# Kernel tuning notes

Measured on AMD Instinct MI355X. Metric: run time of the kernel, lower is better.

The kernel has to match this reference:

```python
import jax, jax.numpy as jnp
from jax import lax

D_MODEL = 1024
BATCH = 8
SEQ = 4096
DEPTH = 4

GRID_W = 64
CTX_LEN = 256
N_MIXERS = 3
D_FF = 2816
N_MOD = 9
ALPHA = (2 * DEPTH) ** 0.25
BETA = (8 * DEPTH) ** -0.25
LN_EPS = 1e-5

ML_INNER = 2 * D_MODEL
ML_HEADS = 4
ML_HEAD_DIM = ML_INNER // ML_HEADS
ML_QKV_BLOCK = 4
ML_CHUNK = 64
ML_CONV = 3

AT_HEADS = 16
AT_KV_HEADS = 4
AT_HEAD_DIM = 64
AT_WINDOW = 128
AT_BLOCK = 128
AT_SIDE_BLOCKS = -(-AT_WINDOW // AT_BLOCK)
ROPE_BASE = 10000.0

SC_WIDTH = 3

N_A = (DEPTH + 2) // N_MIXERS
N_B = (DEPTH + 1) // N_MIXERS
N_C = DEPTH // N_MIXERS


def layer_norm(x, g, b):
    xf = x.astype(jnp.float32)
    mu = xf.mean(-1, keepdims=True)
    var = jnp.mean(jnp.square(xf - mu), -1, keepdims=True)
    return ((xf - mu) * lax.rsqrt(var + LN_EPS) * g.astype(jnp.float32) + b.astype(jnp.float32)).astype(x.dtype)


def modulate(s, m, slot):
    return s * (1 + m[..., 3 * slot + 1, :]) + m[..., 3 * slot, :]


def gate_of(m, slot):
    return m[..., 3 * slot + 2, :]


def residual_post_norm(s, y, gate, weight, g, b):
    return layer_norm(ALPHA * s + weight * gate * y, g, b)


def swiglu(u, w_in, w_out):
    g, v = jnp.split(u @ w_in, 2, axis=-1)
    return (jax.nn.silu(g) * v) @ w_out


def dwconv_centred(u, w):
    K, C = w.shape
    return lax.conv_general_dilated(u, w[:, None, :], window_strides=(1,), padding=[(K // 2, K // 2)],
                                    dimension_numbers=('NWC', 'WIO', 'NWC'), feature_group_count=C)


def blockdiag(u, w):
    nblk, bs, _ = w.shape
    return jnp.einsum('blnc,ncd->blnd', u.reshape(u.shape[:2] + (nblk, bs)), w).reshape(u.shape)


def axial_rope(n_tokens, head_dim):
    rows_n = n_tokens // GRID_W
    rows = jnp.repeat(jnp.arange(rows_n), GRID_W).astype(jnp.float32)
    cols = jnp.tile(jnp.arange(GRID_W), rows_n).astype(jnp.float32)
    axis_dim = head_dim // 2
    freqs = ROPE_BASE ** (-jnp.arange(0, axis_dim, 2, dtype=jnp.float32) / axis_dim)
    ang = jnp.concatenate([rows[:, None] * freqs, cols[:, None] * freqs], axis=-1)
    return jnp.cos(ang), jnp.sin(ang)


def apply_rope(x, cos, sin):
    xf = x.astype(jnp.float32).reshape(x.shape[:-1] + (-1, 2))
    x1, x2 = xf[..., 0], xf[..., 1]
    return jnp.stack([x1 * cos - x2 * sin, x1 * sin + x2 * cos], axis=-1).reshape(x.shape).astype(x.dtype)


def sink_attend(q, k, v, mask, sink):
    G, R = q.shape[2], q.shape[3]
    s = jnp.einsum('bqgrd,bkgd->bgrqk', q, k).astype(jnp.float32)
    if mask is not None:
        s = jnp.where(mask, s, -jnp.inf)
    sk = sink.astype(jnp.float32).reshape(1, G, R, 1, 1)
    mx = jnp.maximum(s.max(-1, keepdims=True), sk)
    p = jnp.exp(s - mx)
    den = p.sum(-1, keepdims=True) + jnp.exp(sk - mx)
    return jnp.einsum('bgrqk,bkgd->bqgrd', (p / den).astype(v.dtype), v)


def window_attention(ul, uc, w_qkv, sink, w_o, ctx_out):
    B, S, _ = ul.shape
    Lc = uc.shape[1]
    H, G, d = AT_HEADS, AT_KV_HEADS, AT_HEAD_DIM
    R = H // G
    P = AT_SIDE_BLOCKS * AT_BLOCK
    nb = S // AT_BLOCK
    KW = (2 * AT_SIDE_BLOCKS + 1) * AT_BLOCK

    def proj(u):
        L = u.shape[1]
        q, k, v = jnp.split(u @ w_qkv, [H * d, (H + G) * d], axis=-1)
        return q.reshape(B, L, G, R, d) * d ** -0.5, k.reshape(B, L, G, d), v.reshape(B, L, G, d)

    ql, kl, vl = proj(ul)
    qc, kc, vc = proj(uc)
    cos, sin = axial_rope(S, d)
    ql = apply_rope(ql, cos[:, None, None], sin[:, None, None])
    kl = apply_rope(kl, cos[:, None], sin[:, None])

    def band(a):
        ab = jnp.pad(a, ((0, 0), (P, P), (0, 0), (0, 0))).reshape(B, nb + 2 * AT_SIDE_BLOCKS, AT_BLOCK, G, d)
        win = jnp.concatenate([ab[:, o:o + nb] for o in range(2 * AT_SIDE_BLOCKS + 1)], axis=2)
        return jnp.moveaxis(win, 1, 0)

    qb = jnp.moveaxis(ql.reshape(B, nb, AT_BLOCK, G, R, d), 1, 0)
    q_pos = jnp.arange(nb)[:, None] * AT_BLOCK + jnp.arange(AT_BLOCK)
    k_pos = jnp.arange(nb)[:, None] * AT_BLOCK - P + jnp.arange(KW)
    valid = ((jnp.abs(q_pos[:, :, None] - k_pos[:, None, :]) <= AT_WINDOW)
             & (k_pos >= 0)[:, None, :] & (k_pos < S)[:, None, :])
    mask = jnp.concatenate([valid, jnp.ones((nb, AT_BLOCK, Lc), dtype=bool)], axis=-1)

    def attend_block(args):
        q, kw, vw, m = args
        return sink_attend(q, jnp.concatenate([kw, kc], axis=1), jnp.concatenate([vw, vc], axis=1), m, sink)

    ol = lax.map(attend_block, (qb, band(kl), band(vl), mask))
    yl = jnp.moveaxis(ol, 0, 1).reshape(B, S, H * d) @ w_o
    yc = sink_attend(qc, kc, vc, None, sink).reshape(B, Lc, H * d) @ w_o if ctx_out else None
    return yl, yc


def mlstm_chunked(q, k, v, ig, fg, state):
    B, H, L, dh = q.shape
    T = ML_CHUNK
    nc = L // T
    k = k * dh ** -0.5
    chunk = lambda a: jnp.moveaxis(a.reshape((B, H, nc, T) + a.shape[3:]), 2, 0)
    logf = jax.nn.log_sigmoid(fg)
    causal = jnp.tril(jnp.ones((T, T), dtype=bool))

    def step(carry, inp):
        C, n, m = carry
        qc, kc, vc, ic, lf = inp
        b = jnp.cumsum(lf, axis=-1)
        g = b[..., -1]
        d_intra = jnp.where(causal, b[..., :, None] - b[..., None, :] + ic[..., None, :], -jnp.inf)
        d_inter = b + m[..., None]
        m_t = jnp.maximum(d_inter, d_intra.max(-1))
        w_intra = jnp.einsum('bhtd,bhsd->bhts', qc, kc) * jnp.exp(d_intra - m_t[..., None])
        w_inter = jnp.exp(d_inter - m_t)
        num = jnp.einsum('bhts,bhse->bhte', w_intra, vc) + w_inter[..., None] * jnp.einsum('bhtd,bhde->bhte', qc, C)
        den = w_intra.sum(-1) + w_inter * jnp.einsum('bhtd,bhd->bht', qc, n)
        h = num / jnp.maximum(jnp.abs(den), jnp.exp(-m_t))[..., None]
        a = g[..., None] - b + ic
        m_new = jnp.maximum(g + m, a.max(-1))
        w_s = jnp.exp(a - m_new[..., None])
        decay = jnp.exp(g + m - m_new)
        C = decay[..., None, None] * C + jnp.einsum('bhsd,bhse->bhde', kc * w_s[..., None], vc)
        n = decay[..., None] * n + jnp.einsum('bhs,bhsd->bhd', w_s, kc)
        return (C, n, m_new), h

    state, hs = lax.scan(step, state, (chunk(q), chunk(k), chunk(v), chunk(ig), chunk(logf)))
    return state, jnp.moveaxis(hs, 0, 2).reshape(B, H, L, dh)


def mlstm_mixer(ul, uc, w_up, conv_w, conv_b, w_qkv, w_if, b_if, skip, norm_g, w_down, ctx_out):
    E, H, dh = ML_INNER, ML_HEADS, ML_HEAD_DIM
    B = ul.shape[0]

    def prep(u):
        L = u.shape[1]
        xm, z = jnp.split(u @ w_up, 2, axis=-1)
        xc = jax.nn.silu(dwconv_centred(xm, conv_w) + conv_b)
        q, k, v = blockdiag(xc, w_qkv[0]), blockdiag(xc, w_qkv[1]), blockdiag(xm, w_qkv[2])
        gates = (jnp.einsum('ble,xeg->xbgl', q, w_if[:, :E]) + jnp.einsum('ble,xeg->xbgl', k, w_if[:, E:2 * E])
                 + jnp.einsum('ble,xeg->xbgl', v, w_if[:, 2 * E:])).astype(jnp.float32) \
            + b_if.astype(jnp.float32)[:, None, :, None]
        heads = lambda a: a.reshape(B, L, H, dh).transpose(0, 2, 1, 3).astype(jnp.float32)
        return xc, z, heads(q), heads(k), heads(v), gates

    p_c, p_l = prep(uc), prep(ul)
    zero = (jnp.zeros((B, H, dh, dh), jnp.float32), jnp.zeros((B, H, dh), jnp.float32), jnp.zeros((B, H), jnp.float32))

    def scan_dir(p, direction, state):
        q, k, v, gates = p[2:]
        ig, fg = gates[direction, :, :H], gates[direction, :, H:]
        if direction == 1:
            q, k, v, ig, fg = [jnp.flip(a, axis=2) for a in (q, k, v, ig, fg)]
        state, h = mlstm_chunked(q, k, v, ig, fg, state)
        return state, (jnp.flip(h, axis=2) if direction == 1 else h)

    st_f, hc_f = scan_dir(p_c, 0, zero)
    st_b, hc_b = scan_dir(p_c, 1, zero)
    _, hl_f = scan_dir(p_l, 0, st_f)
    _, hl_b = scan_dir(p_l, 1, st_b)

    def finish(p, h):
        xc, z = p[0], p[1]
        L = xc.shape[1]
        h = jax.nn.sigmoid(z.astype(jnp.float32)).reshape(B, L, H, dh) * h.transpose(0, 2, 1, 3)
        mu = h.mean(-1, keepdims=True)
        var = jnp.mean(jnp.square(h - mu), -1, keepdims=True)
        h = ((h - mu) * lax.rsqrt(var + LN_EPS) * norm_g.astype(jnp.float32).reshape(H, dh)).reshape(B, L, E)
        return (h.astype(xc.dtype) + skip * xc) @ w_down

    return finish(p_l, hl_f + hl_b), (finish(p_c, hc_f + hc_b) if ctx_out else None)


def short_conv_mixer(u, w_in, conv_w, w_out):
    bg, cg, xt = jnp.split(u @ w_in, 3, axis=-1)
    return (bg * dwconv_centred(cg * xt, conv_w)) @ w_out


def setup_inputs(seed: int = 0) -> dict:
    key = jax.random.key(seed)
    ks = jax.random.split(key, 26)
    f32 = jnp.float32
    nrm = lambda k, shape, s: jax.random.normal(k, shape, f32) * s
    D, E, H, F = D_MODEL, ML_INNER, ML_HEADS, D_FF
    at_cols = (AT_HEADS + 2 * AT_KV_HEADS) * AT_HEAD_DIM
    ml_b_if = jnp.concatenate([nrm(ks[15], (N_A, 2, H), 0.1),
                               jnp.linspace(3.0, 6.0, H, dtype=f32) + nrm(ks[16], (N_A, 2, H), 0.1)], axis=-1)
    return {
        'x': nrm(ks[0], (BATCH, SEQ, D), 1.0),
        'c': nrm(ks[1], (BATCH, D), 1.0),
        'ctx': nrm(ks[2], (BATCH, CTX_LEN, D), 1.0),
        'c_ctx': nrm(ks[3], (D,), 1.0),
        'mod_w': nrm(ks[4], (DEPTH, D, N_MOD * D), 0.5 * D ** -0.5),
        'mod_b': nrm(ks[5], (DEPTH, N_MOD * D), 0.02),
        'ln_g': 1.0 + nrm(ks[6], (DEPTH, 3, D), 0.02),
        'ln_b': nrm(ks[7], (DEPTH, 3, D), 0.02),
        'ffn_w_in': nrm(ks[8], (DEPTH, 2, D, 2 * F), D ** -0.5),
        'ffn_w_out': nrm(ks[9], (DEPTH, 2, F, D), BETA * F ** -0.5),
        'ml_w_up': nrm(ks[10], (N_A, D, 2 * E), D ** -0.5),
        'ml_conv_w': nrm(ks[11], (N_A, ML_CONV, E), ML_CONV ** -0.5),
        'ml_conv_b': nrm(ks[12], (N_A, E), 0.02),
        'ml_w_qkv': nrm(ks[13], (N_A, 3, E // ML_QKV_BLOCK, ML_QKV_BLOCK, ML_QKV_BLOCK), ML_QKV_BLOCK ** -0.5),
        'ml_w_if': nrm(ks[14], (N_A, 2, 3 * E, 2 * H), 0.1 * (3 * E) ** -0.5),
        'ml_b_if': ml_b_if,
        'ml_skip': 1.0 + nrm(ks[17], (N_A, E), 0.02),
        'ml_norm_g': 1.0 + nrm(ks[18], (N_A, E), 0.02),
        'ml_w_down': nrm(ks[19], (N_A, E, D), BETA * E ** -0.5),
        'at_w_qkv': nrm(ks[20], (N_B, D, at_cols), D ** -0.5),
# ... rest of the reference not shown
```

## Files before the change

### kernel.hip

```cpp
#include <hip/hip_runtime.h>
#include <hip/hip_cooperative_groups.h>
#include <cstdio>
#include <cstdint>
namespace cg = cooperative_groups;

typedef unsigned short bf16_t;
typedef short bf16x8 __attribute__((ext_vector_type(8)));
typedef short bf16x4 __attribute__((ext_vector_type(4)));
typedef float f32x4 __attribute__((ext_vector_type(4)));
typedef unsigned u32x2 __attribute__((ext_vector_type(2)));
typedef unsigned u32x4 __attribute__((ext_vector_type(4)));

constexpr int D = 1024, NB = 8, SEQ = 4096, LC = 256, DEPTH = 4, FF = 2816, EI = 2048, DH = 512;
constexpr int NLAT = NB * SEQ, NCTX = NB * LC, MROWS = NLAT + NCTX;
constexpr int TOKB = LC + SEQ;
constexpr int NCH = TOKB / 64;
constexpr int GB = 2, NG = NB / GB, RG = GB * TOKB;
constexpr int NSEQ = GB * 8;
constexpr float ALPHA = 1.681792830507429f, LN_EPS = 1e-5f;
constexpr int LDS_BYTES = 144 * 1024;

constexpr size_t al256(size_t x) { return (x + 255) & ~(size_t)255; }
constexpr size_t O_WFI = 0;
constexpr size_t O_WFO = O_WFI + (size_t)8 * 5632 * 1024 * 2;
constexpr size_t O_WUP = O_WFO + (size_t)8 * 1024 * 2816 * 2;
constexpr size_t O_WDN = O_WUP + (size_t)2 * 4096 * 1024 * 2;
constexpr size_t O_WAQ = O_WDN + (size_t)2 * 1024 * 2048 * 2;
constexpr size_t O_WAO = O_WAQ + (size_t)1536 * 1024 * 2;
constexpr size_t O_WSI = O_WAO + (size_t)1024 * 1024 * 2;
constexpr size_t O_WSO = O_WSI + (size_t)3072 * 1024 * 2;
constexpr size_t O_WG = O_WSO + (size_t)1024 * 1024 * 2;
constexpr size_t O_MODT = O_WG + (size_t)2 * 16 * 6144 * 2;
constexpr size_t O_ROPE = O_MODT + (size_t)4 * 9 * 9216 * 4;
constexpr size_t O_HCTX = O_ROPE + (size_t)2 * 4096 * 32 * 4;
constexpr size_t O_U = O_HCTX + (size_t)NCTX * D * 4;
constexpr size_t O_R = O_U + (size_t)MROWS * D * 2;
constexpr size_t O_XZ = O_R;
constexpr size_t O_QK = O_XZ + (size_t)RG * 4096 * 2;
constexpr size_t O_KT = O_QK + (size_t)RG * 4096 * 2;
constexpr size_t O_VT = O_KT + (size_t)GB * EI * TOKB * 2;
constexpr size_t O_SP = O_VT + (size_t)GB * EI * TOKB * 2;
constexpr size_t O_HD = O_SP + (size_t)NSEQ * NCH * 4096 * 2;
constexpr size_t O_FIN = O_HD + (size_t)2 * RG * EI * 2;
constexpr size_t O_GAT = O_FIN + (size_t)RG * EI * 2;
constexpr size_t SZ_ST = (size_t)NSEQ * TOKB * 4;
constexpr size_t O_BL = O_GAT, O_IG = O_BL + SZ_ST, O_WIN = O_IG + SZ_ST, O_FLO = O_WIN + SZ_ST, O_DEN = O_FLO + SZ_ST, O_WSS = O_DEN + SZ_ST;
constexpr size_t O_GC = O_WSS + SZ_ST;
constexpr size_t O_REND_ML = O_GC + (size_t)3 * NSEQ * NCH * 4 + 256;
constexpr size_t O_ACT = O_R;
constexpr size_t O_AKR = O_R + (size_t)MROWS * 3072 * 2;
constexpr size_t O_AVT = O_AKR + (size_t)NB * 4 * TOKB * 64 * 2;
constexpr size_t O_REND_AT = O_AVT + (size_t)NB * 4 * TOKB * 64 * 2;
constexpr size_t O_BAR = (O_REND_ML > O_REND_AT ? O_REND_ML : O_REND_AT);
constexpr size_t WS_END = O_BAR + 3456 * 4 + 256;

struct Params {
  const float* in[25];
  float* out;
  char* ws;
  int nph; int pad0;
  unsigned prog[126];
};

#define GAS __attribute__((address_space(1)))
#define IN(k) ((const float*)(const GAS float*)p.in[(k) + cx.z])
struct Ctx { int tid, bid, nb, z; char* ws; float* out; };
extern __shared__ __attribute__((aligned(16))) char lds_raw[];

__device__ __forceinline__ unsigned pk2(float lo, float hi) { unsigned r; asm volatile("v_cvt_pk_bf16_f32 %0, %1, %2" : "=v"(r) : "v"(lo), "v"(hi)); return r; }
__device__ __forceinline__ float bf2f(unsigned short v) { return __uint_as_float(((unsigned)v) << 16); }
__device__ __forceinline__ float bflo(unsigned v) { return __uint_as_float(v << 16); }
__device__ __forceinline__ float bfhi(unsigned v) { return __uint_as_float(v & 0xffff0000u); }
__device__ __forceinline__ float silu_f(float x) { return x * __builtin_amdgcn_rcpf(1.f + __expf(-x)); }
__device__ __forceinline__ float sigm_f(float x) { return __builtin_amdgcn_rcpf(1.f + __expf(-x)); }
__device__ __forceinline__ float shi(float v, int srclane) { return __int_as_float(__builtin_amdgcn_ds_bpermute(srclane << 2, __float_as_int(v))); }
__device__ __forceinline__ float shx(float v, int m, int lane) { return shi(v, lane ^ m); }
__device__ __forceinline__ float wave_sum(float v, int lane) {
// ... 1 lines not shown
  for (int o = 1; o < 64; o <<= 1) v += shx(v, o, lane);
  return v;
}
__device__ __forceinline__ bf16x8 mk8(u32x4 v) { union { u32x4 u; bf16x8 b; } x; x.u = v; return x.b; }
__device__ __forceinline__ bf16x8 mk8(u32x2 a, u32x2 b) { union { u32x4 u; bf16x8 b; } x; x.u = (u32x4){a.x, a.y, b.x, b.y}; return x.b; }
__device__ __forceinline__ float* hrow(const Ctx& cx, int row) { return row < NLAT ? cx.out + (size_t)row * D : (float*)(cx.ws + O_HCTX) + (size_t)(row - NLAT) * D; }
#define MFMA16(a, b, c) __builtin_amdgcn_mfma_f32_16x16x32_bf16(a, b, c, 0, 0, 0)

constexpr int BM = 256, BK = 64, HALF = 128, HT = HALF * BK, NXCD = 8, WGM = 8;
__device__ __forceinline__ int lds_byte(int r, int c) {
  int st = (r >> 4) * 2 + (c >> 5), rr = r & 15, cc = c & 31, ob = rr * 64 + cc * 2;
  return st * 1024 + (ob ^ (((ob >> 9) & 1) << 5));
}
__device__ __forceinline__ void stage_rc(int b, int& R, int& C) {
  int st = b / 1024, sb = b % 1024, swz = sb ^ (((sb >> 9) & 1) << 5);
  R = (st >> 1) * 16 + swz / 64; C = (st & 1) * 32 + (swz % 64) / 2;
}
struct RowMap { int lat0, ctx0, nlat; __device__ __forceinline__ int row0(int pm) const { return pm < nlat ? lat0 + pm * 256 : ctx0 + (pm - nlat) * 256; } };

typedef f32x4 Acc[2][2][4][2];

struct Epi {
  int kind; bf16_t* O; int ldc; const float* modl; int slot; float wgt;
};
__device__ __forceinline__ void run_epi(const Ctx& cx, const Epi& E, const Acc& acc, int r0, int pn, int wr, int wc, int fr, int fq) {
  if (E.kind == 0) {
#pragma unroll
    for (int ai = 0; ai < 2; ++ai)
#pragma unroll
      for (int m = 0; m < 4; ++m) {
        bf16_t* rp = E.O + (size_t)(r0 + ai * HALF + wr * 64 + m * 16 + fr) * E.ldc + pn * 256 + wc * 32 + 4 * fq;
#pragma unroll
        for (int bj = 0; bj < 2; ++bj)
#pragma unroll
          for (int n = 0; n < 2; ++n) {
            f32x4 v = acc[ai][bj][m][n];
            u32x2 o; o.x = pk2(v[0], v[1]); o.y = pk2(v[2], v[3]);
            *(u32x2*)(rp + bj * HALF + n * 16) = o;
          }
      }
  } else if (E.kind == 1) {
#pragma unroll
    for (int ai = 0; ai < 2; ++ai)
#pragma unroll
      for (int m = 0; m < 4; ++m) {
        bf16_t* rp = E.O + (size_t)(r0 + ai * HALF + wr * 64 + m * 16 + fr) * FF + pn * 128 + wc * 16 + 4 * fq;
#pragma unroll
        for (int bj = 0; bj < 2; ++bj) {
          f32x4 g = acc[ai][bj][m][0], v = acc[ai][bj][m][1];
          u32x2 o; o.x = pk2(silu_f(g[0]) * v[0], silu_f(g[1]) * v[1]); o.y = pk2(silu_f(g[2]) * v[2], silu_f(g[3]) * v[3]);
          *(u32x2*)(rp + bj * 64) = o;
        }
      }
  } else {
    const int midx = r0 < NLAT ? (r0 >> 12) : 8;
    const float* gp = E.modl + (size_t)midx * 9216 + (3 * E.slot + 2) * D + pn * 256 + wc * 32 + 4 * fq;
    f32x4 gv[2][2];
#pragma unroll
    for (int bj = 0; bj < 2; ++bj)
#pragma unroll
      for (int n = 0; n < 2; ++n) gv[bj][n] = *(const f32x4*)(gp + bj * HALF + n * 16) * E.wgt;
#pragma unroll
    for (int ai = 0; ai < 2; ++ai)
#pragma unroll
      for (int m = 0; m < 4; ++m) {
        float* rp = hrow(cx, r0 + ai * HALF + wr * 64 + m * 16 + fr) + pn * 256 + wc * 32 + 4 * fq;
        f32x4 h[2][2];
#pragma unroll
        for (int bj = 0; bj < 2; ++bj)
#pragma unroll
          for (int n = 0; n < 2; ++n) h[bj][n] = *(const f32x4*)(rp + bj * HALF + n * 16);
#pragma unroll
        for (int bj = 0; bj < 2; ++bj)
#pragma unroll
          for (int n = 0; n < 2; ++n) *(f32x4*)(rp + bj * HALF + n * 16) = h[bj][n] * ALPHA + gv[bj][n] * acc[ai][bj][m][n];
        __builtin_amdgcn_sched_barrier(0);
      }
  }
}

#define LAS __attribute__((address_space(3)))
__device__ __forceinline__ void gemm_phase(const Ctx& cx, const bf16_t* __restrict__ A, RowMap am, const bf16_t* __restrict__ Bt, int K, int nM, int nN, RowMap cm, const Epi& epi) {
  LAS unsigned char* lds = (LAS unsigned char*)lds_raw;
  constexpr int HTB = HT * 2;
  const int tid = cx.tid, wid = tid >> 6, lane = tid & 63, wr = wid >> 2, wc = wid & 3, fr = lane & 15, fq = lane >> 4;
  unsigned voff[2];
#pragma unroll
  for (int i = 0; i < 2; ++i) { int R, C; stage_rc(tid * 16 + i * 8192, R, C); voff[i] = (unsigned)(R * K + C) * 2u; }
  const size_t kstep = (size_t)(BK * 2), hstep = (size_t)HALF * K * 2;
  const unsigned ldsw = (unsigned)wid * 1024u;
  const int aoff = lds_byte(wr * 64 + fr, fq * 8), boff = lds_byte(wc * 32 + fr, fq * 8);
#define G_SA(b, h) (((b) * 2 + (h)) * HTB)
#define G_SB(b, h) ((4 + (b) * 2 + (h)) * HTB)
#define STAGE(bufoff, gbase) do { _Pragma("unroll") for (int _i = 0; _i < 2; ++_i) \
    __builtin_amdgcn_global_load_lds((const unsigned*)((const char*)(gbase) + voff[_i]), (LAS unsigned*)(lds + (bufoff) + ldsw + _i * 8192), 16, 0, 0); } while (0)
#define LDA(dst, b, h) do { _Pragma("unroll") for (int m = 0; m < 4; ++m) _Pragma("unroll") for (int k = 0; k < 2; ++k) dst[m][k] = *(const LAS bf16x8*)(lds + G_SA(b, h) + aoff + m * 2048 + k * 1024); } while (0)
#define LDB(dst, b, h) do { _Pragma("unroll") for (int n = 0; n < 2; ++n) _Pragma("unroll") for (int k = 0; k < 2; ++k) dst[n][k] = *(const LAS bf16x8*)(lds + G_SB(b, h) + boff + n * 2048 + k * 1024); } while (0)
#define MMA(ai, bj, At, Bt_) do { __builtin_amdgcn_s_setprio(1); _Pragma("unroll") for (int m = 0; m < 4; ++m) _Pragma("unroll") for (int n = 0; n < 2; ++n) _Pragma("unroll") for (int k = 0; k < 2; ++k) \
      acc[ai][bj][m][n] = MFMA16(Bt_[n][k], At[m][k], acc[ai][bj][m][n]); \
    __builtin_amdgcn_s_setprio(0); } while (0)
#define WAIT_V(n) asm volatile("s_waitcnt vmcnt(" #n ")" ::: "memory")
#define WAIT_L(n) asm volatile("s_waitcnt lgkmcnt(" #n ")" ::: "memory")
#define BAR __builtin_amdgcn_s_barrier()
#define SCHED __builtin_amdgcn_sched_barrier(0)
  const int nwg = nM * nN;
// ... 143 lines not shown
      if (r < I_AO) { transpose_item<0>(IN(21), 1024, 1024, (bf16_t*)(ws + O_WAO), scr, r, lane); continue; } r -= I_AO;
      if (r < I_SI) { transpose_item<0>(IN(22), 1024, 3072, (bf16_t*)(ws + O_WSI), scr, r, lane); continue; } r -= I_SI;
      transpose_item<0>(IN(24), 1024, 1024, (bf16_t*)(ws + O_WSO), scr, r, lane);
    }
  }
  {
    const int gt = cx.bid * 512 + tid, gs = cx.nb * 512;
    bf16_t* wg = (bf16_t*)(ws + O_WG);
    for (int i = gt; i < 2 * 16 * 6144; i += gs) {
      const int j = i / (16 * 6144), xg = (i / 6144) & 15, k = i % 6144, x = xg >> 3, g = xg & 7;
      const float* wif = IN(14) + (size_t)(j * 2 + x) * 6144 * 8;
      float v;
      const int knat = (k & ~31) + 16 * ((k >> 2) & 1) + 4 * ((k >> 3) & 3) + (k & 3);
      if (k < 2048) v = wif[(size_t)knat * 8 + g];
      else if (k < 4096) v = wif[(size_t)knat * 8 + g] * 22.627416997969522f;
      else {
        const int c = k - 4096, blk = c >> 2, cc = c & 3;
        const float* wv = IN(13) + ((size_t)(j * 3 + 2) * 512 + blk) * 16 + cc * 4;
        v = 0.f;
        for (int d2 = 0; d2 < 4; ++d2) v += wv[d2] * wif[(size_t)(4096 + 4 * blk + d2) * 8 + g];
      }
      wg[i] = (bf16_t)(pk2(v, 0.f) & 0xffff);
    }
    float* rc = (float*)(ws + O_ROPE); float* rs = rc + 4096 * 32;
    for (int i = gt; i < 4096 * 32; i += gs) {
      const int pos = i >> 5, pp = i & 31, jf = pp & 15;
      const float fr_ = __builtin_amdgcn_exp2f(-(float)jf * (13.287712379549449f / 16.f));
      float rev = (float)(pp < 16 ? (pos >> 6) : (pos & 63)) * fr_ * 0.15915494309189535f;
      rev -= rintf(rev);
      rc[i] = __builtin_amdgcn_cosf(rev); rs[i] = __builtin_amdgcn_sinf(rev);
    }
  }
}

template <int MODE>
__device__ __forceinline__ void lnmod_phase(const Params& p, const Ctx& cx, int lnidx  , int layer, int slot) {
  const int lane = cx.tid & 63, gw = cx.bid * 8 + (cx.tid >> 6), NGW = cx.nb * 8;
  const int nrows = MODE == 2 ? NLAT : MROWS;
  const float* lg = IN(6) + (size_t)lnidx * D; const float* lb = IN(7) + (size_t)lnidx * D;
  const float* modl = (const float*)(cx.ws + O_MODT) + (size_t)layer * 9 * 9216;
  bf16_t* U = (bf16_t*)(cx.ws + O_U);
  for (int row = gw; row < nrows; row += NGW) {
    float* hp = hrow(cx, row);
    const float* src = MODE == 0 ? (row < NLAT ? IN(0) + (size_t)row * D : IN(2) + (size_t)(row - NLAT) * D) : hp;
    f32x4 v[4];
#pragma unroll
    for (int j = 0; j < 4; ++j) v[j] = *(const f32x4*)(src + 4 * lane + 256 * j);
    if (MODE != 0) {
      float s = 0.f;
#pragma unroll
      for (int j = 0; j < 4; ++j) s += (v[j][0] + v[j][1]) + (v[j][2] + v[j][3]);
      const float mean = wave_sum(s, lane) * (1.f / D); float s2 = 0.f;
#pragma unroll
      for (int j = 0; j < 4; ++j) { v[j] = v[j] - mean; s2 += (v[j][0] * v[j][0] + v[j][1] * v[j][1]) + (v[j][2] * v[j][2] + v[j][3] * v[j][3]); }
      const float rstd = __builtin_amdgcn_rsqf(wave_sum(s2, lane) * (1.f / D) + LN_EPS);
#pragma unroll
      for (int j = 0; j < 4; ++j) v[j] = v[j] * rstd * *(const f32x4*)(lg + 4 * lane + 256 * j) + *(const f32x4*)(lb + 4 * lane + 256 * j);
    }
#pragma unroll
    for (int j = 0; j < 4; ++j) *(f32x4*)(hp + 4 * lane + 256 * j) = v[j];
    if (MODE != 2) {
      const int midx = row < NLAT ? (row >> 12) : 8;
      const float* sh = modl + (size_t)midx * 9216 + (3 * slot) * D; const float* sc = sh + D;
#pragma unroll
      for (int j = 0; j < 4; ++j) {
        const f32x4 u = v[j] * (*(const f32x4*)(sc + 4 * lane + 256 * j) + 1.f) + *(const f32x4*)(sh + 4 * lane + 256 * j);
        u32x2 o; o.x = pk2(u[0], u[1]); o.y = pk2(u[2], u[3]);
        *(u32x2*)(U + (size_t)row * D + 4 * lane + 256 * j) = o;
      }
    }
  }
}

__device__ __forceinline__ int ml_lrow(int bl, int tok) { return tok < LC ? GB * SEQ + bl * LC + tok : bl * SEQ + (tok - LC); }
__device__ __forceinline__ int ml_nchunk(int x, int st) { return x == 0 ? st : (st < 4 ? 3 - st : 71 - st); }

__device__ __forceinline__ void ml_m0(const Params& p, const Ctx& cx, int j) {
  const int tid = cx.tid;
  char* ws = cx.ws;
  const bf16_t* XZ = (const bf16_t*)(ws + O_XZ);
  bf16_t* QK = (bf16_t*)(ws + O_QK); bf16_t* KT = (bf16_t*)(ws + O_KT); bf16_t* VT = (bf16_t*)(ws + O_VT);
  bf16_t* lk = (bf16_t*)lds_raw;
  bf16_t* lv = lk + 256 * 72;
  const int blk_l = tid & 63, tq = tid >> 6;
  for (int u = cx.bid; u < GB * NCH * 8; u += cx.nb) {
    const int slab = u & 7, ch = (u >> 3) % NCH, bl = u / (8 * NCH);
    const int f0 = slab * 256 + blk_l * 4, blk = f0 >> 2;
    float cw[3][4], cb[4], wq[16], wk[16], wv[16];
#pragma unroll
    for (int k = 0; k < 3; ++k)
#pragma unroll
      for (int c = 0; c < 4; ++c) cw[k][c] = IN(11)[(size_t)(j * 3 + k) * EI + f0 + c];
#pragma unroll
    for (int c = 0; c < 4; ++c) cb[c] = IN(12)[(size_t)j * EI + f0 + c];
#pragma unroll
    for (int i = 0; i < 16; ++i) {
      wq[i] = IN(13)[((size_t)(j * 3 + 0) * 512 + blk) * 16 + i];
      wk[i] = IN(13)[((size_t)(j * 3 + 1) * 512 + blk) * 16 + i] * 0.04419417382415922f;
      wv[i] = IN(13)[((size_t)(j * 3 + 2) * 512 + blk) * 16 + i];
    }
    const int tok0 = ch * 64, seg_lo = tok0 < LC ? 0 : LC, seg_hi = tok0 < LC ? LC : TOKB;
    for (int tt = 0; tt < 8; ++tt) {
      const int tl = tq + 8 * tt, tok = tok0 + tl;
      float xm[3][4];
#pragma unroll
      for (int k = 0; k < 3; ++k) {
        const int t2 = tok + k - 1;
        if (t2 >= seg_lo && t2 < seg_hi) {
          const u32x2 r = *(const u32x2*)(XZ + (size_t)ml_lrow(bl, t2) * 4096 + f0);
          xm[k][0] = bflo(r.x); xm[k][1] = bfhi(r.x); xm[k][2] = bflo(r.y); xm[k][3] = bfhi(r.y);
        } else { xm[k][0] = xm[k][1] = xm[k][2] = xm[k][3] = 0.f; }
      }
      float xc[4], q[4], kk[4], vv[4];
#pragma unroll
      for (int c = 0; c < 4; ++c) xc[c] = silu_f(cw[0][c] * xm[0][c] + cw[1][c] * xm[1][c] + cw[2][c] * xm[2][c] + cb[c]);
#pragma unroll
      for (int d2 = 0; d2 < 4; ++d2) {
        q[d2] = xc[0] * wq[d2] + xc[1] * wq[4 + d2] + xc[2] * wq[8 + d2] + xc[3] * wq[12 + d2];
        kk[d2] = xc[0] * wk[d2] + xc[1] * wk[4 + d2] + xc[2] * wk[8 + d2] + xc[3] * wk[12 + d2];
        vv[d2] = xm[1][0] * wv[d2] + xm[1][1] * wv[4 + d2] + xm[1][2] * wv[8 + d2] + xm[1][3] * wv[12 + d2];
      }
      const size_t lr = ml_lrow(bl, tok);
      u32x2 oq, ok, ov; oq.x = pk2(q[0], q[1]); oq.y = pk2(q[2], q[3]); ok.x = pk2(kk[0], kk[1]); ok.y = pk2(kk[2], kk[3]); ov.x = pk2(vv[0], vv[1]); ov.y = pk2(vv[2], vv[3]);
      const int fp = (f0 & ~31) + 8 * ((f0 >> 2) & 3) + 4 * ((f0 >> 4) & 1);
      *(u32x2*)(QK + lr * 4096 + fp) = oq;
      *(u32x2*)(QK + lr * 4096 + 2048 + fp) = ok;
      const int fl = blk_l * 4;
      lk[(fl + 0) * 72 + tl] = (bf16_t)(ok.x & 0xffff); lk[(fl + 1) * 72 + tl] = (bf16_t)(ok.x >> 16); lk[(fl + 2) * 72 + tl] = (bf16_t)(ok.y & 0xffff); lk[(fl + 3) * 72 + tl] = (bf16_t)(ok.y >> 16);
      lv[(fl + 0) * 72 + tl] = (bf16_t)(ov.x & 0xffff); lv[(fl + 1) * 72 + tl] = (bf16_t)(ov.x >> 16); lv[(fl + 2) * 72 + tl] = (bf16_t)(ov.y & 0xffff); lv[(fl + 3) * 72 + tl] = (bf16_t)(ov.y >> 16);
    }
    __syncthreads();
    {
      const int arr = tid >> 8, fr_ = tid & 255;
      const bf16_t* src = (arr ? lv : lk) + fr_ * 72;
      const int feat = slab * 256 + fr_;
      bf16_t* dst = (arr ? VT : KT) + (((size_t)bl * NCH + ch) * (EI / 16) + (feat >> 4)) * 1024 + (feat & 15) * 32;
#pragma unroll
      for (int i = 0; i < 8; ++i) *(u32x4*)(dst + (i >> 2) * 512 + (i & 3) * 8) = *(const u32x4*)(src + 8 * i);
    }
    __syncthreads();
  }
}

__device__ __forceinline__ void ml_gates(const Params& p, const Ctx& cx, int j) {
  const int tid = cx.tid, lane = tid & 63, wave = tid >> 6, fr = lane & 15, fq = lane >> 4;
  char* ws = cx.ws;
  const bf16_t* XZ = (const bf16_t*)(ws + O_XZ); const bf16_t* QK = (const bf16_t*)(ws + O_QK);
  const bf16_t* WG = (const bf16_t*)(ws + O_WG) + (size_t)j * 16 * 6144;
// ... 100 lines not shown
      for (int a = 0; a < 4; ++a) { kf[a] = *(const bf16x8*)(rowp[a] + 2048 + ks * 32); qf[a] = *(const bf16x8*)(rowp[a] + ks * 32); }
#pragma unroll
      for (int a = 0; a < 4; ++a)
#pragma unroll
        for (int c2 = 0; c2 < 4; ++c2) acc[a][c2] = MFMA16(kf[a], qf[c2], acc[a][c2]);
    }
    __builtin_amdgcn_wave_barrier(); asm volatile("s_waitcnt lgkmcnt(0)" ::: "memory");
    bf16_t* spu = SP + (size_t)(seq * NCH + nc) * 4096;
#pragma unroll
    for (int tb = 0; tb < 4; ++tb) {
      const int t = tb * 16 + fr;
      const float bt = sb_[t], mtt = smt[t];
      float dsum = 0.f;
#pragma unroll
      for (int sbk = 0; sbk < 4; ++sbk) {
        float vals[4];
#pragma unroll
        for (int jj = 0; jj < 4; ++jj) {
          const int s = sbk * 16 + 4 * fq + jj;
          const bool ok = x == 0 ? (s <= t) : (s >= t);
          vals[jj] = ok ? acc[sbk][tb][jj] * __expf(bt - sb_[s] + si_[s] - mtt) : 0.f;
        }
        u32x2 o; o.x = pk2(vals[0], vals[1]); o.y = pk2(vals[2], vals[3]);
        *(u32x2*)(spu + t * 64 + sbk * 16 + 4 * fq) = o;
        dsum += (bflo(o.x) + bfhi(o.x)) + (bflo(o.y) + bfhi(o.y));
      }
      dsum += shx(dsum, 16, lane); dsum += shx(dsum, 32, lane);
      if (fq == 0) DEN[(size_t)seq * TOKB + tok0 + t] = dsum;
    }
    __builtin_amdgcn_wave_barrier(); asm volatile("s_waitcnt lgkmcnt(0)" ::: "memory");
  }
}

constexpr int NEB = 2, NSL = 512 / (16 * NEB);
__device__ __forceinline__ void ml_m2(const Params& p, const Ctx& cx) {
  const int tid = cx.tid, lane = tid & 63, wave = tid >> 6, fr = lane & 15, fq = lane >> 4;
  char* ws = cx.ws;
  const bf16_t* QK = (const bf16_t*)(ws + O_QK); const bf16_t* KT = (const bf16_t*)(ws + O_KT); const bf16_t* VT = (const bf16_t*)(ws + O_VT);
  const bf16_t* SP = (const bf16_t*)(ws + O_SP);
  bf16_t* HD = (bf16_t*)(ws + O_HD);
  const float* WIN = (const float*)(ws + O_WIN); const float* FLO = (const float*)(ws + O_FLO); const float* DEN = (const float*)(ws + O_DEN); const float* WSS = (const float*)(ws + O_WSS);
  const float* DEC = (const float*)(ws + O_GC) + 2 * NSEQ * NCH;
  f32x4* red = (f32x4*)lds_raw;
  f32x4* rn = (f32x4*)(lds_raw + 131072);
  for (int idx = cx.bid >> 3; idx < 2 * NSL; idx += cx.nb >> 3) {
    const int seq = (cx.bid & 7) * 2 + idx / NSL, es = idx % NSL, x = (seq >> 2) & 1, h = seq & 3, bl = seq >> 3;
    const int d0 = wave * 64, e0 = es * 16 * NEB;
    f32x4 C[4][NEB + 1];
#pragma unroll
    for (int a = 0; a < 4; ++a)
#pragma unroll
      for (int b = 0; b < NEB + 1; ++b) C[a][b] = (f32x4){0.f, 0.f, 0.f, 0.f};
    const int tbo = wave >> 1, ebo = __builtin_amdgcn_readfirstlane(wave & 1);
    bf16x8 qc[4][2], kf[4][2], sf0, sf1;
    u32x4 vr[NEB][2];
    f32x4 wv[2][2];
#define M2_LOAD_Q(ST) do { const int _t0 = ml_nchunk(x, (ST)) * 64; _Pragma("unroll") for (int tb = 0; tb < 4; ++tb) { \
        const bf16_t* qp = QK + (size_t)ml_lrow(bl, _t0 + tb * 16 + fr) * 4096 + h * DH + d0 + 8 * fq; \
        qc[tb][0] = *(const bf16x8*)qp; qc[tb][1] = *(const bf16x8*)(qp + 32); } } while (0)
#define M2_LOAD_KV(ST) do { const int _nc = ml_nchunk(x, (ST)), _t0 = _nc * 64; \
        _Pragma("unroll") for (int db = 0; db < 4; ++db) { const bf16_t* kp = KT + (((size_t)bl * NCH + _nc) * (EI / 16) + ((h * DH + d0) >> 4) + db) * 1024 + fr * 32 + 8 * fq; \
          kf[db][0] = *(const bf16x8*)kp; kf[db][1] = *(const bf16x8*)(kp + 512); } \
        _Pragma("unroll") for (int eb = 0; eb < NEB; ++eb) { const bf16_t* vp = VT + (((size_t)bl * NCH + _nc) * (EI / 16) + ((h * DH + e0) >> 4) + eb) * 1024 + fr * 32 + 8 * fq; \
          vr[eb][0] = *(const u32x4*)vp; vr[eb][1] = *(const u32x4*)(vp + 512); } \
        _Pragma("unroll") for (int ks = 0; ks < 2; ++ks) { const float* wp = WSS + (size_t)seq * TOKB + _t0 + 32 * ks + 8 * fq; \
          wv[ks][0] = *(const f32x4*)wp; wv[ks][1] = *(const f32x4*)(wp + 4); } \
        const bf16_t* sp = SP + (size_t)(seq * NCH + _nc) * 4096 + (tbo * 16 + fr) * 64 + 8 * fq; \
        sf0 = *(const bf16x8*)sp; sf1 = *(const bf16x8*)(sp + 32); } while (0)
    M2_LOAD_Q(0); M2_LOAD_KV(0);
    for (int st = 0; st < NCH; ++st) {
      const int nc = ml_nchunk(x, st), tok0 = nc * 64, stn = st + 1 < NCH ? st + 1 : st;
      const size_t tix = (size_t)seq * TOKB + tok0 + tbo * 16 + 4 * fq;
      const f32x4 win = *(const f32x4*)(WIN + tix), flo = *(const f32x4*)(FLO + tix), deni = *(const f32x4*)(DEN + tix);
      const float decay = DEC[seq * NCH + nc];
#pragma unroll
      for (int eb = 0; eb < NEB + 1; ++eb) {
        bf16x8 cb0, cb1;
        { const f32x4 lo = C[0][eb], hi = C[1][eb]; cb0 = mk8((u32x4){pk2(lo[0], lo[1]), pk2(lo[2], lo[3]), pk2(hi[0], hi[1]), pk2(hi[2], hi[3])}); }
        { const f32x4 lo = C[2][eb], hi = C[3][eb]; cb1 = mk8((u32x4){pk2(lo[0], lo[1]), pk2(lo[2], lo[3]), pk2(hi[0], hi[1]), pk2(hi[2], hi[3])}); }
        f32x4 pa[4];
#pragma unroll
        for (int tb = 0; tb < 4; ++tb) pa[tb] = MFMA16(qc[tb][0], cb0, ((f32x4){0.f, 0.f, 0.f, 0.f}));
#pragma unroll
        for (int tb = 0; tb < 4; ++tb) pa[tb] = MFMA16(qc[tb][1], cb1, pa[tb]);
#pragma unroll
        for (int tb = 0; tb < 4; ++tb) {
          if (eb < NEB) red[((wave * 4 + tb) * NEB + eb) * 64 + lane] = pa[tb];
          else if (fr == 0) rn[(wave * 4 + tb) * 4 + fq] = pa[tb];
        }
      }
      M2_LOAD_Q(stn);
// ... 333 lines not shown
    else if (EN(1) && op == OP_LNF) { MKCTX lnmod_phase<2>(p, cx, a, 0, 0); }
    else if (EN(2) && op == OP_M0) { MKCTX ml_m0(p, cx, a); }
    else if (EN(3) && op == OP_GAT) { MKCTX ml_gates(p, cx, a); }
    else if (EN(4) && op == OP_S) { MKCTX ml_s(p, cx); }
    else if (EN(5) && op == OP_M2) { MKCTX ml_m2(p, cx); }
    else if (EN(6) && op == OP_FIN) { MKCTX ml_fin(p, cx, a); }
    else if (EN(7) && op == OP_APREP) { MKCTX at_prep(p, cx); }
    else if (EN(8) && op == OP_ACORE) { MKCTX at_core(p, cx); }
    else if (EN(9) && op == OP_SCONV) { MKCTX sc_conv(p, cx); }
    else if (EN(10)) {
      MKCTX
      char* ws = cx.ws;
      const RowMap idm{0, 0, 1 << 30};
      bf16_t* U = (bf16_t*)(ws + O_U); bf16_t* ACT = (bf16_t*)(ws + O_ACT);
      const float* MODT = (const float*)(ws + O_MODT);
      const int nrep = op == OP_DNUP ? 2 : 1;
      for (int rep = 0; rep < nrep; ++rep) {
        const int op2 = op == OP_DNUP ? (rep == 0 ? (int)OP_UP : (int)OP_DN) : op;
        const int c2 = (op == OP_DNUP && rep == 0) ? c + 1 : c;
        Ctx cg_ = cx;
        if (op == OP_DNUP && rep == 1) cg_.bid = (cx.bid + cx.nb - 32) % cx.nb;
        const bf16_t* A = U; const bf16_t* Bt; int K = 1024, nM = MROWS / 256, nN; RowMap am = idm, cm = idm;
        Epi E; E.kind = 2; E.O = ACT; E.ldc = 0; E.modl = MODT + (size_t)b * 9 * 9216; E.slot = 1; E.wgt = 1.0f;
        if (op2 == OP_FFI) { Bt = (const bf16_t*)(ws + O_WFI) + (size_t)a * 5632 * 1024; nN = 22; E.kind = 1; if (c) nM = NLAT / 256; }
        else if (op2 == OP_FFO) { A = ACT; Bt = (const bf16_t*)(ws + O_WFO) + (size_t)a * 1024 * 2816; K = 2816; nN = 4; E.slot = c & 3; E.wgt = 0.5f; if (c & 4) nM = NLAT / 256; }
        else if (op2 == OP_UP) { Bt = (const bf16_t*)(ws + O_WUP) + (size_t)a * 4096 * 1024; nM = RG / 256; nN = 16; am = RowMap{c2 * GB * SEQ, NLAT + c2 * GB * LC, GB * SEQ / 256}; E.kind = 0; E.O = (bf16_t*)(ws + O_XZ); E.ldc = 4096; }
        else if (op2 == OP_DN) { A = (const bf16_t*)(ws + O_FIN); Bt = (const bf16_t*)(ws + O_WDN) + (size_t)a * 1024 * 2048; K = 2048; nM = RG / 256; nN = 4; cm = RowMap{c2 * GB * SEQ, NLAT + c2 * GB * LC, GB * SEQ / 256}; }
        else if (op2 == OP_AQ) { Bt = (const bf16_t*)(ws + O_WAQ); nN = 6; E.kind = 0; E.ldc = 1536; }
        else if (op2 == OP_AO) { Bt = (const bf16_t*)(ws + O_WAO); nN = 4; }
        else if (op2 == OP_SI) { Bt = (const bf16_t*)(ws + O_WSI); nN = 12; E.kind = 0; E.ldc = 3072; }
        else { Bt = (const bf16_t*)(ws + O_WSO); nN = 4; }
        gemm_phase(cg_, A, am, Bt, K, nM, nN, cm, E);
      }
    }
    if (ph == 0) grid.sync(); else xcd_barrier(xbar, xcc, xst);
#ifdef DUP_OP
    if (op == DUP_OP && rep + 1 < DUP_N) { ++rep; --ph; } else rep = 0;
#endif
  }
}

static int build_program(unsigned* prog) {
  int n = 0;
  auto W = [&](int op, int a, int b, int c) { prog[n++] = (unsigned)op | ((unsigned)a << 8) | ((unsigned)b << 16) | ((unsigned)c << 24); };
  W(OP_PRO, 0, 0, 0);
  W(OP_LN0, 0, 0, 0);
  for (int layer = 0; layer < DEPTH; ++layer) {
    const int kind = layer % 3, j = layer / 3;
// ... 37 lines not shown
```

Measured before the change: 12.66 ms.

## Defer LayerNorm apply into GEMM residual epilogue and pre-tile mLSTM Q/SP layouts

The LayerNorm pass in MODE 1 now only saves per-row mean and rstd and no longer writes the normalised residual back. The residual GEMM epilogue re-applies the normalisation, using ALPHA-prescaled gamma/beta tables, while it adds the gated sublayer output. This removes one full fp32 read-modify-write of the hidden state per sub-layer. Separately, the mLSTM prep writes Q a second time into a fragment-tiled buffer, and the score-probability buffer is stored in MFMA-fragment order, so the core loop does contiguous 16-byte loads. The cost is extra workspace, a duplicate Q write, and more per-element work in the epilogue.

```diff
diff --git a/kernel.hip b/kernel.hip
--- a/kernel.hip
+++ b/kernel.hip
@@ -46,13 +46,16 @@
 constexpr size_t SZ_ST = (size_t)NSEQ * TOKB * 4;
 constexpr size_t O_BL = O_GAT, O_IG = O_BL + SZ_ST, O_WIN = O_IG + SZ_ST, O_FLO = O_WIN + SZ_ST, O_DEN = O_FLO + SZ_ST, O_WSS = O_DEN + SZ_ST;
 constexpr size_t O_GC = O_WSS + SZ_ST;
-constexpr size_t O_REND_ML = O_GC + (size_t)3 * NSEQ * NCH * 4 + 256;
+constexpr size_t O_QF = O_GC + (size_t)3 * NSEQ * NCH * 4 + 256;
+constexpr size_t O_REND_ML = O_QF + (size_t)GB * EI * TOKB * 2;
 constexpr size_t O_ACT = O_R;
 constexpr size_t O_AKR = O_R + (size_t)MROWS * 3072 * 2;
 constexpr size_t O_AVT = O_AKR + (size_t)NB * 4 * TOKB * 64 * 2;
 constexpr size_t O_REND_AT = O_AVT + (size_t)NB * 4 * TOKB * 64 * 2;
 constexpr size_t O_BAR = (O_REND_ML > O_REND_AT ? O_REND_ML : O_REND_AT);
-constexpr size_t WS_END = O_BAR + 3456 * 4 + 256;
+constexpr size_t O_STATS = O_BAR + 3456 * 4 + 256;
+constexpr size_t O_LNT = O_STATS + (size_t)MROWS * 8 + 256;
+constexpr size_t WS_END = O_LNT + (size_t)12 * 2 * D * 4 + 256;
 
 struct Params {
   const float* in[25];
@@ -100,8 +103,9 @@
 
 struct Epi {
   int kind; bf16_t* O; int ldc; const float* modl; int slot; float wgt;
+  int ln;
 };
-__device__ __forceinline__ void run_epi(const Ctx& cx, const Epi& E, const Acc& acc, int r0, int pn, int wr, int wc, int fr, int fq) {
+__device__ __forceinline__ void run_epi(const Ctx& cx, const Epi E, const Acc& acc, int r0, int pn, int wr, int wc, int fr, int fq) {
   if (E.kind == 0) {
 #pragma unroll
     for (int ai = 0; ai < 2; ++ai)
@@ -132,17 +136,25 @@
       }
   } else {
     const int midx = r0 < NLAT ? (r0 >> 12) : 8;
-    const float* gp = E.modl + (size_t)midx * 9216 + (3 * E.slot + 2) * D + pn * 256 + wc * 32 + 4 * fq;
-    f32x4 gv[2][2];
+    const int cb = pn * 256 + wc * 32 + 4 * fq;
+    const float* gp = E.modl + (size_t)midx * 9216 + (3 * E.slot + 2) * D + cb;
+    f32x4 gv[2][2], lg[2][2], lb[2][2];
 #pragma unroll
     for (int bj = 0; bj < 2; ++bj)
 #pragma unroll
-      for (int n = 0; n < 2; ++n) gv[bj][n] = *(const f32x4*)(gp + bj * HALF + n * 16) * E.wgt;
+      for (int n = 0; n < 2; ++n) {
+        gv[bj][n] = *(const f32x4*)(gp + bj * HALF + n * 16) * E.wgt;
+        if (E.ln >= 0) { const float* lt = (const float*)(cx.ws + O_LNT) + (size_t)E.ln * 2 * D + cb + bj * HALF + n * 16; lg[bj][n] = *(const f32x4*)lt; lb[bj][n] = *(const f32x4*)(lt + D); }
+        else { lg[bj][n] = (f32x4){1.f, 1.f, 1.f, 1.f}; lb[bj][n] = (f32x4){0.f, 0.f, 0.f, 0.f}; }
+      }
 #pragma unroll
     for (int ai = 0; ai < 2; ++ai)
 #pragma unroll
       for (int m = 0; m < 4; ++m) {
-        float* rp = hrow(cx, r0 + ai * HALF + wr * 64 + m * 16 + fr) + pn * 256 + wc * 32 + 4 * fq;
+        const int row = r0 + ai * HALF + wr * 64 + m * 16 + fr;
+        float* rp = hrow(cx, row) + cb;
+        float mean = 0.f, rstd = 1.f;
+        if (E.ln >= 0) { const float2 st = *(const float2*)((const float*)(cx.ws + O_STATS) + (size_t)row * 2); mean = st.x; rstd = st.y; }
         f32x4 h[2][2];
 #pragma unroll
         for (int bj = 0; bj < 2; ++bj)
@@ -151,14 +163,14 @@
 #pragma unroll
         for (int bj = 0; bj < 2; ++bj)
 #pragma unroll
-          for (int n = 0; n < 2; ++n) *(f32x4*)(rp + bj * HALF + n * 16) = h[bj][n] * ALPHA + gv[bj][n] * acc[ai][bj][m][n];
+          for (int n = 0; n < 2; ++n) *(f32x4*)(rp + bj * HALF + n * 16) = ((h[bj][n] - mean) * rstd) * lg[bj][n] + lb[bj][n] + gv[bj][n] * acc[ai][bj][m][n];
         __builtin_amdgcn_sched_barrier(0);
       }
   }
 }
 
 #define LAS __attribute__((address_space(3)))
-__device__ __forceinline__ void gemm_phase(const Ctx& cx, const bf16_t* __restrict__ A, RowMap am, const bf16_t* __restrict__ Bt, int K, int nM, int nN, RowMap cm, const Epi& epi) {
+__device__ __forceinline__ void gemm_phase(const Ctx& cx, const bf16_t* __restrict__ A, RowMap am, const bf16_t* __restrict__ Bt, int K, int nM, int nN, RowMap cm, const Epi epi) {
   LAS unsigned char* lds = (LAS unsigned char*)lds_raw;
   constexpr int HTB = HT * 2;
   const int tid = cx.tid, wid = tid >> 6, lane = tid & 63, wr = wid >> 2, wc = wid & 3, fr = lane & 15, fq = lane >> 4;
@@ -348,6 +360,7 @@
       }
       wg[i] = (bf16_t)(pk2(v, 0.f) & 0xffff);
     }
+    { float* lnt = (float*)(ws + O_LNT); for (int i = gt; i < 12 * D; i += gs) { const int l = i / D, c2 = i % D; lnt[(size_t)l * 2 * D + c2] = IN(6)[i] * ALPHA; lnt[(size_t)l * 2 * D + D + c2] = IN(7)[i] * ALPHA; } }
     float* rc = (float*)(ws + O_ROPE); float* rs = rc + 4096 * 32;
     for (int i = gt; i < 4096 * 32; i += gs) {
       const int pos = i >> 5, pp = i & 31, jf = pp & 15;
@@ -380,11 +393,14 @@
 #pragma unroll
       for (int j = 0; j < 4; ++j) { v[j] = v[j] - mean; s2 += (v[j][0] * v[j][0] + v[j][1] * v[j][1]) + (v[j][2] * v[j][2] + v[j][3] * v[j][3]); }
       const float rstd = __builtin_amdgcn_rsqf(wave_sum(s2, lane) * (1.f / D) + LN_EPS);
+      if (MODE == 1 && lane == 0) *(float2*)((float*)(cx.ws + O_STATS) + (size_t)row * 2) = make_float2(mean, rstd);
 #pragma unroll
       for (int j = 0; j < 4; ++j) v[j] = v[j] * rstd * *(const f32x4*)(lg + 4 * lane + 256 * j) + *(const f32x4*)(lb + 4 * lane + 256 * j);
     }
-#pragma unroll
-    for (int j = 0; j < 4; ++j) *(f32x4*)(hp + 4 * lane + 256 * j) = v[j];
+    if (MODE != 1) {
+#pragma unroll
+      for (int j = 0; j < 4; ++j) *(f32x4*)(hp + 4 * lane + 256 * j) = MODE == 0 ? v[j] * ALPHA : v[j];
+    }
     if (MODE != 2) {
       const int midx = row < NLAT ? (row >> 12) : 8;
       const float* sh = modl + (size_t)midx * 9216 + (3 * slot) * D; const float* sc = sh + D;
@@ -405,7 +421,7 @@
   const int tid = cx.tid;
   char* ws = cx.ws;
   const bf16_t* XZ = (const bf16_t*)(ws + O_XZ);
-  bf16_t* QK = (bf16_t*)(ws + O_QK); bf16_t* KT = (bf16_t*)(ws + O_KT); bf16_t* VT = (bf16_t*)(ws + O_VT);
+  bf16_t* QK = (bf16_t*)(ws + O_QK); bf16_t* KT = (bf16_t*)(ws + O_KT); bf16_t* VT = (bf16_t*)(ws + O_VT); bf16_t* QF = (bf16_t*)(ws + O_QF);
   bf16_t* lk = (bf16_t*)lds_raw;
   bf16_t* lv = lk + 256 * 72;
   const int blk_l = tid & 63, tq = tid >> 6;
@@ -450,6 +466,7 @@
       u32x2 oq, ok, ov; oq.x = pk2(q[0], q[1]); oq.y = pk2(q[2], q[3]); ok.x = pk2(kk[0], kk[1]); ok.y = pk2(kk[2], kk[3]); ov.x = pk2(vv[0], vv[1]); ov.y = pk2(vv[2], vv[3]);
       const int fp = (f0 & ~31) + 8 * ((f0 >> 2) & 3) + 4 * ((f0 >> 4) & 1);
       *(u32x2*)(QK + lr * 4096 + fp) = oq;
+      *(u32x2*)(QF + ((((((size_t)bl * NCH + ch) * 4 + (f0 >> 9)) * 8 + ((f0 >> 6) & 7)) * 4 + (tl >> 4)) * 2 + ((f0 >> 5) & 1)) * 512 + (tl & 15) * 32 + 8 * ((f0 >> 2) & 3) + 4 * ((f0 >> 4) & 1)) = oq;
       *(u32x2*)(QK + lr * 4096 + 2048 + fp) = ok;
       const int fl = blk_l * 4;
       lk[(fl + 0) * 72 + tl] = (bf16_t)(ok.x & 0xffff); lk[(fl + 1) * 72 + tl] = (bf16_t)(ok.x >> 16); lk[(fl + 2) * 72 + tl] = (bf16_t)(ok.y & 0xffff); lk[(fl + 3) * 72 + tl] = (bf16_t)(ok.y >> 16);
@@ -596,7 +613,7 @@
           vals[jj] = ok ? acc[sbk][tb][jj] * __expf(bt - sb_[s] + si_[s] - mtt) : 0.f;
         }
         u32x2 o; o.x = pk2(vals[0], vals[1]); o.y = pk2(vals[2], vals[3]);
-        *(u32x2*)(spu + t * 64 + sbk * 16 + 4 * fq) = o;
+        *(u32x2*)(spu + tb * 1024 + ((sbk * 16 + 4 * fq) >> 5) * 512 + fr * 32 + ((sbk * 16 + 4 * fq) & 31)) = o;
         dsum += (bflo(o.x) + bfhi(o.x)) + (bflo(o.y) + bfhi(o.y));
       }
       dsum += shx(dsum, 16, lane); dsum += shx(dsum, 32, lane);
@@ -611,7 +628,7 @@
   const int tid = cx.tid, lane = tid & 63, wave = tid >> 6, fr = lane & 15, fq = lane >> 4;
   char* ws = cx.ws;
   const bf16_t* QK = (const bf16_t*)(ws + O_QK); const bf16_t* KT = (const bf16_t*)(ws + O_KT); const bf16_t* VT = (const bf16_t*)(ws + O_VT);
-  const bf16_t* SP = (const bf16_t*)(ws + O_SP);
+  const bf16_t* SP = (const bf16_t*)(ws + O_SP); const bf16_t* QF = (const bf16_t*)(ws + O_QF);
   bf16_t* HD = (bf16_t*)(ws + O_HD);
   const float* WIN = (const float*)(ws + O_WIN); const float* FLO = (const float*)(ws + O_FLO); const float* DEN = (const float*)(ws + O_DEN); const float* WSS = (const float*)(ws + O_WSS);
   const float* DEC = (const float*)(ws + O_GC) + 2 * NSEQ * NCH;
@@ -629,9 +646,9 @@
     bf16x8 qc[4][2], kf[4][2], sf0, sf1;
     u32x4 vr[NEB][2];
     f32x4 wv[2][2];
-#define M2_LOAD_Q(ST) do { const int _t0 = ml_nchunk(x, (ST)) * 64; _Pragma("unroll") for (int tb = 0; tb < 4; ++tb) { \
-        const bf16_t* qp = QK + (size_t)ml_lrow(bl, _t0 + tb * 16 + fr) * 4096 + h * DH + d0 + 8 * fq; \
-        qc[tb][0] = *(const bf16x8*)qp; qc[tb][1] = *(const bf16x8*)(qp + 32); } } while (0)
+#define M2_LOAD_Q(ST) do { const int _nq = ml_nchunk(x, (ST)); _Pragma("unroll") for (int tb = 0; tb < 4; ++tb) { \
+        const bf16_t* qp = QF + ((((((size_t)bl * NCH + _nq) * 4 + h) * 8 + wave) * 4 + tb) * 2) * 512 + fr * 32 + 8 * fq; \
+        qc[tb][0] = *(const bf16x8*)qp; qc[tb][1] = *(const bf16x8*)(qp + 512); } } while (0)
 #define M2_LOAD_KV(ST) do { const int _nc = ml_nchunk(x, (ST)), _t0 = _nc * 64; \
         _Pragma("unroll") for (int db = 0; db < 4; ++db) { const bf16_t* kp = KT + (((size_t)bl * NCH + _nc) * (EI / 16) + ((h * DH + d0) >> 4) + db) * 1024 + fr * 32 + 8 * fq; \
           kf[db][0] = *(const bf16x8*)kp; kf[db][1] = *(const bf16x8*)(kp + 512); } \
@@ -639,8 +656,8 @@
           vr[eb][0] = *(const u32x4*)vp; vr[eb][1] = *(const u32x4*)(vp + 512); } \
         _Pragma("unroll") for (int ks = 0; ks < 2; ++ks) { const float* wp = WSS + (size_t)seq * TOKB + _t0 + 32 * ks + 8 * fq; \
           wv[ks][0] = *(const f32x4*)wp; wv[ks][1] = *(const f32x4*)(wp + 4); } \
-        const bf16_t* sp = SP + (size_t)(seq * NCH + _nc) * 4096 + (tbo * 16 + fr) * 64 + 8 * fq; \
-        sf0 = *(const bf16x8*)sp; sf1 = *(const bf16x8*)(sp + 32); } while (0)
+        const bf16_t* sp = SP + (size_t)(seq * NCH + _nc) * 4096 + tbo * 1024 + fr * 32 + 8 * fq; \
+        sf0 = *(const bf16x8*)sp; sf1 = *(const bf16x8*)(sp + 512); } while (0)
     M2_LOAD_Q(0); M2_LOAD_KV(0);
     for (int st = 0; st < NCH; ++st) {
       const int nc = ml_nchunk(x, st), tok0 = nc * 64, stn = st + 1 < NCH ? st + 1 : st;
@@ -1020,8 +1037,9 @@
         if (op == OP_DNUP && rep == 1) cg_.bid = (cx.bid + cx.nb - 32) % cx.nb;
         const bf16_t* A = U; const bf16_t* Bt; int K = 1024, nM = MROWS / 256, nN; RowMap am = idm, cm = idm;
         Epi E; E.kind = 2; E.O = ACT; E.ldc = 0; E.modl = MODT + (size_t)b * 9 * 9216; E.slot = 1; E.wgt = 1.0f;
+        E.ln = b * 3 + 1 - 1;
         if (op2 == OP_FFI) { Bt = (const bf16_t*)(ws + O_WFI) + (size_t)a * 5632 * 1024; nN = 22; E.kind = 1; if (c) nM = NLAT / 256; }
-        else if (op2 == OP_FFO) { A = ACT; Bt = (const bf16_t*)(ws + O_WFO) + (size_t)a * 1024 * 2816; K = 2816; nN = 4; E.slot = c & 3; E.wgt = 0.5f; if (c & 4) nM = NLAT / 256; }
+        else if (op2 == OP_FFO) { A = ACT; Bt = (const bf16_t*)(ws + O_WFO) + (size_t)a * 1024 * 2816; K = 2816; nN = 4; E.slot = c & 3; E.wgt = 0.5f; E.ln = b * 3 + (c & 3) - 1; if (c & 4) nM = NLAT / 256; }
         else if (op2 == OP_UP) { Bt = (const bf16_t*)(ws + O_WUP) + (size_t)a * 4096 * 1024; nM = RG / 256; nN = 16; am = RowMap{c2 * GB * SEQ, NLAT + c2 * GB * LC, GB * SEQ / 256}; E.kind = 0; E.O = (bf16_t*)(ws + O_XZ); E.ldc = 4096; }
         else if (op2 == OP_DN) { A = (const bf16_t*)(ws + O_FIN); Bt = (const bf16_t*)(ws + O_WDN) + (size_t)a * 1024 * 2048; K = 2048; nM = RG / 256; nN = 4; cm = RowMap{c2 * GB * SEQ, NLAT + c2 * GB * LC, GB * SEQ / 256}; }
         else if (op2 == OP_AQ) { Bt = (const bf16_t*)(ws + O_WAQ); nN = 6; E.kind = 0; E.ldc = 1536; }
```

After: 12.29 ms. -2.9%, faster.
